# Optimization experiments

Hardware: AMD Instinct MI355X
Metric: run time of the kernel (lower is better)

The kernel has to match this reference:

```python
import jax, jax.numpy as jnp
from jax import lax

D_MODEL = 2048
BATCH = 2
SEQ = 4096
DEPTH = 1
DEC_BATCH = 8
DEC_SEQ = 4
PAST_LEN = 16384

HEAD_DIM = 128
MIX_WIDTH = D_MODEL
CONV_CH = D_MODEL // 4
ATTN_WIDTH = MIX_WIDTH - CONV_CH
N_ATTN_HEADS = ATTN_WIDTH // HEAD_DIM
DILATION_GROUPS = ((128, 1), (512, 4), (2048, 16))
HEADS_PER_GROUP = N_ATTN_HEADS // len(DILATION_GROUPS)
CONV_K = 31
FFN_HIDDEN = ((8 * D_MODEL + 2) // 3 + 255) // 256 * 256
ROPE_THETA = 10000.0
DEEPNORM_ALPHA = (2.0 * DEPTH) ** 0.25
DEEPNORM_BETA = (8.0 * DEPTH) ** -0.25
LN_EPS = 1e-5
Q_BLOCK = 128
ATTN_SCALE = HEAD_DIM ** -0.5
W_IN_COLS = 3 * ATTN_WIDTH + 2 * CONV_CH
SPLITS = (ATTN_WIDTH, 2 * ATTN_WIDTH, 3 * ATTN_WIDTH, 3 * ATTN_WIDTH + CONV_CH)


def _layer_norm(x, g, b):
    xf = x.astype(jnp.float32)
    mu = jnp.mean(xf, axis=-1, keepdims=True)
    var = jnp.mean(jnp.square(xf - mu), axis=-1, keepdims=True)
    return ((xf - mu) * lax.rsqrt(var + LN_EPS) * g.astype(jnp.float32) + b.astype(jnp.float32)).astype(x.dtype)


def _rope(x, pos):
    half = HEAD_DIM // 2
    inv = ROPE_THETA ** (-jnp.arange(half, dtype=jnp.float32) / half)
    ang = pos.astype(jnp.float32)[:, None] * inv[None, :]
    cos = jnp.cos(ang)[:, None, :]
    sin = jnp.sin(ang)[:, None, :]
    x1 = x[..., :half].astype(jnp.float32)
    x2 = x[..., half:].astype(jnp.float32)
    return jnp.concatenate([x1 * cos - x2 * sin, x2 * cos + x1 * sin], axis=-1).astype(x.dtype)


def _attend(s, v, spec):
    m = jnp.max(s, axis=-1, keepdims=True)
    e = jnp.exp(s - m)
    den = jnp.sum(e, axis=-1, keepdims=True)
    out = jnp.einsum(spec, (e / den).astype(v.dtype), v)
    lse = (m + jnp.log(den))[..., 0]
    return out, lse


def _dilated_prompt(q, k, v, window, dilation):
    B, S, H, Dh = q.shape
    L = S // dilation
    nk = window // dilation
    n_blk = -(-L // Q_BLOCK)
    Lp = n_blk * Q_BLOCK

    def to_classes(t):
        return t.reshape(B, L, dilation, H, Dh).transpose(0, 2, 1, 3, 4)

    qb = jnp.pad(to_classes(q), ((0, 0), (0, 0), (0, Lp - L), (0, 0), (0, 0)))
    qb = qb.reshape(B, dilation, n_blk, Q_BLOCK, H, Dh)
    kpad = ((0, 0), (0, 0), (nk, Lp - L), (0, 0), (0, 0))
    kc = jnp.pad(to_classes(k), kpad)
    vc = jnp.pad(to_classes(v), kpad)
    blk = jnp.arange(n_blk)[:, None]
    idx = blk * Q_BLOCK + jnp.arange(Q_BLOCK + nk)[None, :]
    kb = kc[:, :, idx]
    vb = vc[:, :, idx]
    s = jnp.einsum('brnqhe,brnkhe->brnhqk', qb, kb).astype(jnp.float32) * ATTN_SCALE
    qq = jnp.arange(Q_BLOCK)[:, None]
    kk = jnp.arange(Q_BLOCK + nk)[None, :]
    dist = qq - kk + nk
    kidx = blk[:, :, None] * Q_BLOCK + kk[None] - nk
    valid = (dist >= 0)[None] & (dist <= nk)[None] & (kidx >= 0)
    s = jnp.where(valid[None, None, :, None], s, -jnp.inf)
    out, lse = _attend(s, vb, 'brnhqk,brnkhe->brnqhe')
    out = out.reshape(B, dilation, Lp, H, Dh)[:, :, :L].transpose(0, 2, 1, 3, 4).reshape(B, S, H, Dh)
    lse = lse.transpose(0, 1, 2, 4, 3).reshape(B, dilation, Lp, H)[:, :, :L]
    lse = lse.transpose(0, 2, 1, 3).reshape(B, S, H)
    return out, lse


def _dilated_sample(q, k_hist, v_hist, window, dilation):
    B, T, H, Dh = q.shape
    buf = k_hist.shape[1] - T
    nk = window // dilation
    idx = buf + jnp.arange(T)[:, None] - dilation * jnp.arange(nk + 1)[None, :]
    valid = idx >= 0
    idx = jnp.maximum(idx, 0)
    kg = k_hist[:, idx]
    vg = v_hist[:, idx]
    s = jnp.einsum('bthe,btjhe->bhtj', q, kg).astype(jnp.float32) * ATTN_SCALE
    s = jnp.where(valid[None, None], s, -jnp.inf)
    out, lse = _attend(s, vg, 'bhtj,btjhe->bthe')
    return out, lse.transpose(0, 2, 1)


def _layer(x, pos, kv_bufs, conv_buf, w_in, w_out, conv_w, conv_b, conv_ln_g, conv_ln_b,
           ln1_g, ln1_b, w_gate, w_up, w_down, ln2_g, ln2_b):
    B, T, _ = x.shape
    h = jnp.einsum('btd,de->bte', x, w_in)
    q, k, v, a, g = jnp.split(h, SPLITS, axis=-1)
    q = _rope(q.reshape(B, T, N_ATTN_HEADS, HEAD_DIM), pos)
    k = _rope(k.reshape(B, T, N_ATTN_HEADS, HEAD_DIM), pos)
    v = v.reshape(B, T, N_ATTN_HEADS, HEAD_DIM)

    outs, lses, new_kv = [], [], []
    for gi, (window, dilation) in enumerate(DILATION_GROUPS):
        hs = slice(gi * HEADS_PER_GROUP, (gi + 1) * HEADS_PER_GROUP)
        qg, kg, vg = q[:, :, hs], k[:, :, hs], v[:, :, hs]
        kv_new = jnp.stack([kg, vg], axis=2)
        if kv_bufs is None:
            o, l = _dilated_prompt(qg, kg, vg, window, dilation)
            keep = min(window, T)
            new_kv.append(kv_new[:, T - keep:])
        else:
            kv_hist = jnp.concatenate([kv_bufs[gi], kv_new], axis=1)
            o, l = _dilated_sample(qg, kv_hist[:, :, 0], kv_hist[:, :, 1], window, dilation)
            new_kv.append(kv_hist[:, T:])
        outs.append(o)
        lses.append(l)
    alpha = jax.nn.softmax(jnp.stack(lses, axis=0), axis=0)
    attn = jnp.concatenate([o * alpha[i][..., None].astype(o.dtype) for i, o in enumerate(outs)], axis=2)
    attn = attn.reshape(B, T, ATTN_WIDTH)

    u = a * jax.nn.sigmoid(g)
    if conv_buf is None:
        conv_buf = jnp.zeros((B, CONV_K - 1, CONV_CH), u.dtype)
    u_hist = jnp.concatenate([conv_buf, u], axis=1)
    c = lax.conv_general_dilated(u_hist, conv_w[:, None, :].astype(u.dtype), (1,), 'VALID',
                                 dimension_numbers=('NWC', 'WIO', 'NWC'),
                                 feature_group_count=CONV_CH) + conv_b
    c = jax.nn.silu(_layer_norm(c, conv_ln_g, conv_ln_b))
    new_conv = u_hist[:, -(CONV_K - 1):]

    mix = jnp.einsum('bte,ed->btd', jnp.concatenate([attn, c], axis=-1), w_out)
    x1 = _layer_norm(DEEPNORM_ALPHA * x + mix, ln1_g, ln1_b)
    f = jax.nn.silu(jnp.einsum('btd,df->btf', x1, w_gate)) * jnp.einsum('btd,df->btf', x1, w_up)
    f = jnp.einsum('btf,fd->btd', f, w_down)
    x2 = _layer_norm(DEEPNORM_ALPHA * x1 + f, ln2_g, ln2_b)
    return x2, new_kv, new_conv


def setup_inputs(seed: int = 0) -> dict:
    key = jax.random.key(seed)
    ks = jax.random.split(key, 20)
    f32 = jnp.float32
    nrm = lambda k, shape: jax.random.normal(k, shape, f32)
    bufs = [min(w, PAST_LEN) for (w, _) in DILATION_GROUPS]
    kv_shape = lambda n: (DEPTH, DEC_BATCH, n, 2, HEADS_PER_GROUP, HEAD_DIM)
    col_scale = jnp.concatenate([jnp.ones((2 * ATTN_WIDTH,), f32),
                                 jnp.full((ATTN_WIDTH + CONV_CH,), DEEPNORM_BETA, f32),
                                 jnp.ones((CONV_CH,), f32)])
    return {
        'x_prompt': nrm(ks[0], (BATCH, SEQ, D_MODEL)),
        'x_sample': nrm(ks[1], (DEC_BATCH, DEC_SEQ, D_MODEL)),
        'cache_kv_w128': nrm(ks[2], kv_shape(bufs[0])),
        'cache_kv_w512': nrm(ks[3], kv_shape(bufs[1])),
        'cache_kv_w2048': nrm(ks[4], kv_shape(bufs[2])),
        'state_conv': 0.5 * nrm(ks[5], (DEPTH, DEC_BATCH, CONV_K - 1, CONV_CH)),
        'w_in': nrm(ks[6], (DEPTH, D_MODEL, W_IN_COLS)) * D_MODEL ** -0.5 * col_scale,
        'w_out': nrm(ks[7], (DEPTH, MIX_WIDTH, D_MODEL)) * MIX_WIDTH ** -0.5 * DEEPNORM_BETA,
        'conv_w': nrm(ks[8], (DEPTH, CONV_K, CONV_CH)) * CONV_K ** -0.5,
        'conv_b': 0.01 * nrm(ks[9], (DEPTH, CONV_CH)),
        'conv_ln_g': 1.0 + 0.01 * nrm(ks[10], (DEPTH, CONV_CH)),
        'conv_ln_b': 0.01 * nrm(ks[11], (DEPTH, CONV_CH)),
        'ln1_g': 1.0 + 0.01 * nrm(ks[12], (DEPTH, D_MODEL)),
        'ln1_b': 0.01 * nrm(ks[13], (DEPTH, D_MODEL)),
        'w_gate': nrm(ks[14], (DEPTH, D_MODEL, FFN_HIDDEN)) * D_MODEL ** -0.5 * DEEPNORM_BETA,
        'w_up': nrm(ks[15], (DEPTH, D_MODEL, FFN_HIDDEN)) * D_MODEL ** -0.5 * DEEPNORM_BETA,
        'w_down': nrm(ks[16], (DEPTH, FFN_HIDDEN, D_MODEL)) * FFN_HIDDEN ** -0.5 * DEEPNORM_BETA,
        'ln2_g': 1.0 + 0.01 * nrm(ks[17], (DEPTH, D_MODEL)),
        'ln2_b': 0.01 * nrm(ks[18], (DEPTH, D_MODEL)),
    }


def reference(x_prompt, x_sample, cache_kv_w128, cache_kv_w512, cache_kv_w2048, state_conv,
              w_in, w_out, conv_w, conv_b, conv_ln_g, conv_ln_b, ln1_g, ln1_b,
              w_gate, w_up, w_down, ln2_g, ln2_b):
    pos_p = jnp.arange(x_prompt.shape[1], dtype=jnp.int32)
    pos_s = PAST_LEN + jnp.arange(x_sample.shape[1], dtype=jnp.int32)
    xp, xs = x_prompt, x_sample
    kvp = [[], [], []]
    kvs = [[], [], []]
    convp, convs = [], []
    for l in range(DEPTH):
        params = (w_in[l], w_out[l], conv_w[l], conv_b[l], conv_ln_g[l], conv_ln_b[l],
                  ln1_g[l], ln1_b[l], w_gate[l], w_up[l], w_down[l], ln2_g[l], ln2_b[l])
        xp, nkv_p, nconv_p = _layer(xp, pos_p, None, None, *params)
        bufs = (cache_kv_w128[l], cache_kv_w512[l], cache_kv_w2048[l])
        xs, nkv_s, nconv_s = _layer(xs, pos_s, bufs, state_conv[l], *params)
        for gi in range(len(DILATION_GROUPS)):
            kvp[gi].append(nkv_p[gi])
            kvs[gi].append(nkv_s[gi])
        convp.append(nconv_p)
        convs.append(nconv_s)
    y_prompt, y_sample = xp, xs
    new_kv_w128_prompt = jnp.stack(kvp[0], axis=0)
    new_kv_w512_prompt = jnp.stack(kvp[1], axis=0)
    new_kv_w2048_prompt = jnp.stack(kvp[2], axis=0)
    new_conv_prompt = jnp.stack(convp, axis=0)
    new_kv_w128_sample = jnp.stack(kvs[0], axis=0)
    new_kv_w512_sample = jnp.stack(kvs[1], axis=0)
    new_kv_w2048_sample = jnp.stack(kvs[2], axis=0)
    new_conv_sample = jnp.stack(convs, axis=0)
    return (y_prompt, y_sample, new_kv_w128_prompt, new_kv_w512_prompt, new_kv_w2048_prompt, new_conv_prompt,
            new_kv_w128_sample, new_kv_w512_sample, new_kv_w2048_sample, new_conv_sample)
```

## Files before the change

### kernel.hip

```cpp
#include <hip/hip_runtime.h>
#include <hip/hip_cooperative_groups.h>
#include <cstdio>
namespace cg = cooperative_groups;

#define LAS __attribute__((address_space(3)))
typedef unsigned short bf16_t;
typedef short bf16x8 __attribute__((ext_vector_type(8)));
typedef short bf16x4 __attribute__((ext_vector_type(4)));
typedef float f32x4 __attribute__((ext_vector_type(4)));
typedef unsigned u32x4 __attribute__((ext_vector_type(4)));
typedef unsigned u32x2 __attribute__((ext_vector_type(2)));

constexpr int DM = 2048, SEQ = 4096, MP = 8192, MS = 32, MT = MP + MS, MPAD = 8448;
constexpr int AW = 1536, CCH = 512, NIN = 5632, FH = 5632;
constexpr float ALPHA = 1.189207115002721f;
constexpr float LN_EPS = 1e-5f;
constexpr float QSCALE = 0.08838834764831845f * 1.4426950408889634f;

constexpr size_t O_KVP0 = (size_t)MT * DM;
constexpr size_t O_KVP1 = O_KVP0 + 2 * 128 * 1024;
constexpr size_t O_KVP2 = O_KVP1 + 2 * 512 * 1024;
constexpr size_t O_CONVP = O_KVP2 + 2 * 2048 * 1024;
constexpr size_t O_KVS0 = O_CONVP + 2 * 30 * 512;
constexpr size_t O_KVS1 = O_KVS0 + 8 * 128 * 1024;
// ... 315 lines not shown
    __device__ __forceinline__ void operator()(const f32x4 (&acc)[2][2][4][2], const Unit& u, int wr, int wc, int fr, int fq) const {
#pragma unroll
        for (int ai = 0; ai < 2; ++ai)
#pragma unroll
            for (int m = 0; m < 4; ++m) {
                const int r = u.pm * 256 + ai * 128 + wr * 64 + m * 16 + fr;
                const int col = 128 * u.pn + 32 * wc + 8 * fq;
                f32x4 h0, h1;
#pragma unroll
                for (int e = 0; e < 4; ++e) {
                    const float g0 = acc[ai][0][m][0][e], g1 = acc[ai][0][m][1][e];
                    h0[e] = g0 * fast_sigmoid(g0) * acc[ai][1][m][0][e]; h1[e] = g1 * fast_sigmoid(g1) * acc[ai][1][m][1][e];
                }
                *(u32x4*)(H + (size_t)r * FH + col) = pack8(h0, h1);
            }
    }
};
struct EpiNull {
    float* Z;
    __device__ __forceinline__ void operator()(const f32x4 (&acc)[2][2][4][2], const Unit& u, int wr, int wc, int fr, int fq) const {
        float s = 0.f;
#pragma unroll
        for (int ai = 0; ai < 2; ++ai)
#pragma unroll
            for (int bj = 0; bj < 2; ++bj)
#pragma unroll
                for (int m = 0; m < 4; ++m)
#pragma unroll
                    for (int n = 0; n < 2; ++n) s += acc[ai][bj][m][n][0] + acc[ai][bj][m][n][1] + acc[ai][bj][m][n][2] + acc[ai][bj][m][n][3];
        if (s != s) Z[threadIdx.x] = s;
    }
};
struct EpiDown {
    const bf16_t* X1; float* Y;
    __device__ __forceinline__ void operator()(const f32x4 (&acc)[2][2][4][2], const Unit& u, int wr, int wc, int fr, int fq) const {
#pragma unroll
        for (int ai = 0; ai < 2; ++ai)
#pragma unroll
            for (int m = 0; m < 4; ++m) {
                const int r = u.pm * 256 + ai * 128 + wr * 64 + m * 16 + fr;
#pragma unroll
                for (int bj = 0; bj < 2; ++bj) {
                    const size_t o = (size_t)r * DM + u.pn * 256 + bj * 128 + wc * 32 + 8 * fq;
                    const u32x4 xv = *(const u32x4*)(X1 + o);
                    f32x4 z0, z1;
#pragma unroll
                    for (int k = 0; k < 2; ++k) { z0[2 * k] = __uint_as_float(xv[k] << 16); z0[2 * k + 1] = __uint_as_float(xv[k] & 0xffff0000u); z1[2 * k] = __uint_as_float(xv[2 + k] << 16); z1[2 * k + 1] = __uint_as_float(xv[2 + k] & 0xffff0000u); }
                    *(f32x4*)(Y + o) = z0 * ALPHA + acc[ai][bj][m][0]; *(f32x4*)(Y + o + 4) = z1 * ALPHA + acc[ai][bj][m][1];
                }
            }
    }
};

template <int KSTEPS, bool DST_BF16>
__device__ __forceinline__ void skinny_gemm(LAS unsigned char* lds, const bf16_t* A, const bf16_t* Bt, const bf16_t* resid, void* dst) {
    constexpr int K = 8 * 32 * KSTEPS;
    const int tid = threadIdx.x, w = tid >> 6, lane = tid & 63, fr = lane & 15, fq = lane >> 4;
    for (int item = blockIdx.x; item < 256; item += gridDim.x) {
        const int rh = item & 1, cb = item >> 1;
        const bf16_t* ap = A + (size_t)(rh * 16 + fr) * K + w * (32 * KSTEPS) + 8 * fq;
        const bf16_t* bp = Bt + (size_t)(cb * 16 + fr) * K + w * (32 * KSTEPS) + 8 * fq;
        f32x4 acc = {0.f, 0.f, 0.f, 0.f};
#pragma unroll (KSTEPS > 11 ? 11 : KSTEPS)
        for (int s = 0; s < KSTEPS; ++s) { const bf16x8 a = *(const bf16x8*)(ap + 32 * s), bb = *(const bf16x8*)(bp + 32 * s); acc = __builtin_amdgcn_mfma_f32_16x16x32_bf16(bb, a, acc, 0, 0, 0); }
        *(LAS f32x4*)(lds + (w * 64 + lane) * 16) = acc;
        __syncthreads();
        if (w == 0) {
            f32x4 sum = *(const LAS f32x4*)(lds + lane * 16);
#pragma unroll
            for (int ww = 1; ww < 8; ++ww) sum = sum + *(const LAS f32x4*)(lds + (ww * 64 + lane) * 16);
            const int slot = cb * 16 + 4 * fq, col = (slot & ~31) + perm8(slot & 31);
            const size_t o = (size_t)(rh * 16 + fr) * DM + col;
            const u32x2 xv = *(const u32x2*)(resid + o);
            f32x4 z; z[0] = __uint_as_float(xv[0] << 16); z[1] = __uint_as_float(xv[0] & 0xffff0000u); z[2] = __uint_as_float(xv[1] << 16); z[3] = __uint_as_float(xv[1] & 0xffff0000u);
            z = z * ALPHA + sum;
            if (DST_BF16) *(u32x2*)((bf16_t*)dst + o) = pack4(z); else *(f32x4*)((float*)dst + o) = z;
        }
        __syncthreads();
    }
}

__device__ __forceinline__ int src_col_in(int np) {
    const int pn = np >> 8, bj = (np >> 7) & 1, s = np & 127;
    if (pn < 12) { const int wc = s >> 5, n = (s >> 4) & 1, q4 = s & 15; return (2 * pn + bj) * 128 + 64 * n + 16 * wc + q4; }
    if (pn < 18) return (2 * pn + bj) * 128 + (s & ~31) + perm8(s & 31);
    return (bj ? 5120 : 4608) + 128 * (pn - 18) + (s & ~31) + perm8(s & 31);
}
__device__ __forceinline__ void cvt_unit(const float* W, int ldw, int K, int srccol, bf16_t* Bt, int nrow, int k0, int oct) {
    const float* src = W + (size_t)(k0 + 8 * oct) * ldw + srccol;
    f32x4 v[8];
#pragma unroll
    for (int j = 0; j < 8; ++j) v[j] = *(const f32x4*)(src + (size_t)j * ldw);
#pragma unroll
    for (int e = 0; e < 4; ++e) {
        u32x4 o; o.x = cvt_pk_bf16(v[0][e], v[1][e]); o.y = cvt_pk_bf16(v[2][e], v[3][e]); o.z = cvt_pk_bf16(v[4][e], v[5][e]); o.w = cvt_pk_bf16(v[6][e], v[7][e]);
        *(u32x4*)(Bt + (size_t)(nrow + e) * K + k0 + 8 * oct) = o;
    }
}
constexpr int NB_IN = NIN / 32, NB_OUT = DM / 32, NB_GU = 2 * FH / 32, NB_D = DM / 32;
constexpr int U_IN = NB_IN * (DM / 64), U_OUT = NB_OUT * (DM / 64), U_GU = NB_GU * (DM / 64), U_D = NB_D * (FH / 64);
__device__ __forceinline__ void cvt_range(const Params& p, int u0, int u1, int gw, int NW) {
    unsigned char* ws = p.ws;
    const int lane = threadIdx.x & 63, grp = lane >> 3, oct = lane & 7;
    for (int it = u0 + gw; it < u1; it += NW) {
        int r = it;
        if (r < U_IN) { const int nb = r % NB_IN, kb = r / NB_IN, np = nb * 32 + 4 * grp; cvt_unit(p.w_in, NIN, DM, src_col_in(np), (bf16_t*)(ws + WS_WIN), np, kb * 64, oct); continue; }
        r -= U_IN;
        if (r < U_OUT) { const int nb = r % NB_OUT, kb = r / NB_OUT, np = nb * 32 + 4 * grp; cvt_unit(p.w_out, DM, DM, (np & ~31) + perm8(np & 31), (bf16_t*)(ws + WS_WOUT), np, kb * 64, oct); continue; }
        r -= U_OUT;
        if (r < U_GU) { const int nb = r % NB_GU, kb = r / NB_GU, np = nb * 32 + 4 * grp, pn = np >> 8, bj = (np >> 7) & 1, sl = np & 127;
            cvt_unit(bj ? p.w_up : p.w_gate, FH, DM, 128 * pn + (sl & ~31) + perm8(sl & 31), (bf16_t*)(ws + WS_WGU), np, kb * 64, oct); continue; }
        r -= U_GU;
        { const int nb = r % NB_D, kb = r / NB_D, np = nb * 32 + 4 * grp; cvt_unit(p.w_down, DM, FH, (np & ~31) + perm8(np & 31), (bf16_t*)(ws + WS_WD), np, kb * 64, oct); }
    }
}
__device__ __forceinline__ void copy_rows(const f32x4* src, f32x4* dst, size_t per_b, size_t bstride, size_t soff, size_t gt, size_t gs) {
    const size_t n = 8 * per_b;
    for (size_t i0 = gt; i0 < n; i0 += 8 * gs) {
        f32x4 v[8];
#pragma unroll
        for (int u = 0; u < 8; ++u) { const size_t i = i0 + (size_t)u * gs; if (i < n) { const size_t b = i / per_b, o = i - b * per_b; v[u] = __builtin_nontemporal_load(src + b * bstride + soff + o); } }
#pragma unroll
        for (int u = 0; u < 8; ++u) { const size_t i = i0 + (size_t)u * gs; if (i < n) { const size_t b = i / per_b, o = i - b * per_b; __builtin_nontemporal_store(v[u], dst + b * bstride + o); } }
    }
}
__device__ __forceinline__ void copy_caches(const Params& p, size_t gt, size_t gs) {
    copy_rows((const f32x4*)p.c2, (f32x4*)(p.out + O_KVS2), (size_t)(2048 - 4) * 256, (size_t)2048 * 256, 4 * 256, gt, gs);
    copy_rows((const f32x4*)p.c1, (f32x4*)(p.out + O_KVS1), (size_t)(512 - 4) * 256, (size_t)512 * 256, 4 * 256, gt, gs);
    copy_rows((const f32x4*)p.c0, (f32x4*)(p.out + O_KVS0), (size_t)(128 - 4) * 256, (size_t)128 * 256, 4 * 256, gt, gs);
    copy_rows((const f32x4*)p.sconv, (f32x4*)(p.out + O_CONVS), (size_t)26 * 128, (size_t)30 * 128, 4 * 128, gt, gs);
}
__device__ __forceinline__ void phase_convert(const Params& p, LAS unsigned char* lds) {
    const int tid = threadIdx.x, G = gridDim.x, bid = blockIdx.x;
    unsigned char* ws = p.ws;
    { bf16_t* Xb = (bf16_t*)(ws + WS_XB);
      for (size_t i = (size_t)bid * 512 + tid; i < (size_t)MT * DM / 8; i += (size_t)G * 512) {
          const size_t e = i * 8; const float* src = e < (size_t)MP * DM ? p.xp + e : p.xs + (e - (size_t)MP * DM);
          const f32x4 a = *(const f32x4*)src, b = *(const f32x4*)(src + 4);
          *(u32x4*)(Xb + e) = pack8(a, b); } }
    { float* rope = (float*)(ws + WS_ROPE);
      for (int i = bid * 512 + tid; i < 4100 * 64; i += G * 512) {
          const int pr = i >> 6, k = i & 63; const double pos = pr < 4096 ? (double)pr : (double)(16384 + pr - 4096);
          const double inv = exp2(-(double)k * (13.287712379549449 / 64.0));
          double sn, cs; sincos(pos * inv, &sn, &cs);
          rope[2 * i] = (float)cs; rope[2 * i + 1] = (float)sn; } }
    { const int gw = bid * 8 + (tid >> 6), NW = G * 8;
      cvt_range(p, 0, U_IN, gw, NW);
      cvt_range(p, U_IN + U_OUT, U_IN + U_OUT + U_GU, gw, NW); }
}

constexpr int MIXPROBE = 0;
__device__ __forceinline__ unsigned off_b(unsigned row, unsigned ch) { return 256u * row + 16u * (ch ^ (((row & 3) << 2) | ((row >> 2) & 3))); }

__device__ __forceinline__ void attn_prompt_item(const Params& p, LAS unsigned char* lds, int item) {
    const int tid = threadIdx.x, w = tid >> 6, lane = tid & 63, fr = lane & 15, fq = lane >> 4;
    const int blk = item & 31, hs = (item >> 5) & 3, g = (item >> 7) % 3, b = item / 384;
    const int dsh = 2 * g, d = 1 << dsh, rcls = blk & (d - 1), n = blk >> dsh, head = g * 4 + hs;
    const bf16_t* Qb = (const bf16_t*)(p.ws + WS_Q); const bf16_t* Kb = (const bf16_t*)(p.ws + WS_K); const bf16_t* Vb = (const bf16_t*)(p.ws + WS_V);
    bf16_t* AO = (bf16_t*)(p.ws + WS_AO); float* LSE = (float*)(p.ws + WS_LSE);
    {
        const int ch = tid & 15, r0 = tid >> 4;
        u32x4 kv[8], vv[8];
#pragma unroll
        for (int i = 0; i < 8; ++i) {
            const int row = r0 + 32 * i, j = 128 * (n - 1) + row;
            kv[i] = (u32x4){0u, 0u, 0u, 0u}; vv[i] = kv[i];
            if (j >= 0) { const size_t gi = ((size_t)(b * SEQ + j * d + rcls)) * AW + head * 128 + ch * 8; kv[i] = *(const u32x4*)(Kb + gi); vv[i] = *(const u32x4*)(Vb + gi); }
        }
#pragma unroll
        for (int i = 0; i < 8; ++i) { const int row = r0 + 32 * i; *(LAS u32x4*)(lds + off_b(row, ch)) = kv[i]; *(LAS u32x4*)(lds + 65536 + off_b(row, ch)) = vv[i]; }
    }
    const int qi = 16 * w + fr;
    const size_t qrow = (size_t)(b * SEQ + (128 * n + qi) * d + rcls);
    bf16x8 qf[4];
#pragma unroll
    for (int ks = 0; ks < 4; ++ks) qf[ks] = *(const bf16x8*)(Qb + qrow * AW + head * 128 + 32 * ks + 8 * fq);
    __syncthreads();
    f32x4 s[9];
#pragma unroll
    for (int tt = 0; tt < 9; ++tt) {
        const int T = w + tt; s[tt] = (f32x4){0.f, 0.f, 0.f, 0.f};
#pragma unroll
        for (int ks = 0; ks < 4; ++ks) { const bf16x8 kf = *(const LAS bf16x8*)(lds + off_b(16 * T + fr, 4 * ks + fq)); s[tt] = __builtin_amdgcn_mfma_f32_16x16x32_bf16(kf, qf[ks], s[tt], 0, 0, 0); }
    }
    const int kmin = n == 0 ? 128 : 0;
    float mx = -3.0e38f;
#pragma unroll
    for (int tt = 0; tt < 9; ++tt)
#pragma unroll
        for (int e = 0; e < 4; ++e) { const int kk = 16 * (w + tt) + 4 * fq + e; const bool ok = kk >= qi && kk <= qi + 128 && kk >= kmin; s[tt][e] = ok ? s[tt][e] : -3.0e38f; mx = fmaxf(mx, s[tt][e]); }
    mx = fmaxf(mx, __shfl_xor(mx, 16)); mx = fmaxf(mx, __shfl_xor(mx, 32));
    float den = 0.f;
#pragma unroll
    for (int tt = 0; tt < 9; ++tt)
#pragma unroll
        for (int e = 0; e < 4; ++e) { const float pv = __builtin_amdgcn_exp2f(s[tt][e] - mx); s[tt][e] = pv; den += pv; }
    den += __shfl_xor(den, 16); den += __shfl_xor(den, 32);
    f32x4 o[8];
#pragma unroll
    for (int dt = 0; dt < 8; ++dt) o[dt] = (f32x4){0.f, 0.f, 0.f, 0.f};
    const int q4 = (lane & 15) >> 2, p4 = lane & 3;
#pragma unroll
    for (int ku = 0; ku < 5; ++ku) {
        const int T0 = w + 2 * ku, T1 = ku < 4 ? T0 + 1 : T0;
        union { bf16x8 v; unsigned u[4]; } pf;
        pf.u[0] = cvt_pk_bf16(s[2 * ku][0], s[2 * ku][1]); pf.u[1] = cvt_pk_bf16(s[2 * ku][2], s[2 * ku][3]);
        if (ku < 4) { pf.u[2] = cvt_pk_bf16(s[2 * ku + 1][0], s[2 * ku + 1][1]); pf.u[3] = cvt_pk_bf16(s[2 * ku + 1][2], s[2 * ku + 1][3]); } else { pf.u[2] = 0u; pf.u[3] = 0u; }
#pragma unroll
        for (int dt = 0; dt < 8; ++dt) {
            union { bf16x8 v; bf16x4 h[2]; } vf;
            vf.h[0] = __builtin_amdgcn_ds_read_tr16_b64_v4i16((LAS bf16x4*)(lds + 65536 + off_b(16 * T0 + 4 * fq + q4, 2 * dt + (p4 >> 1)) + 8 * (p4 & 1)));
            vf.h[1] = __builtin_amdgcn_ds_read_tr16_b64_v4i16((LAS bf16x4*)(lds + 65536 + off_b(16 * T1 + 4 * fq + q4, 2 * dt + (p4 >> 1)) + 8 * (p4 & 1)));
            o[dt] = __builtin_amdgcn_mfma_f32_16x16x32_bf16(vf.v, pf.v, o[dt], 0, 0, 0);
        }
    }
    const float rden = 1.0f / den;
    bf16_t* orow = AO + qrow * DM + head * 128 + 4 * fq;
#pragma unroll
    for (int dt = 0; dt < 8; ++dt) *(u32x2*)(orow + 16 * dt) = pack4(o[dt] * rden);
    if (fq == 0) LSE[qrow * 12 + head] = mx + __builtin_amdgcn_logf(den);
    __syncthreads();
}

__device__ __forceinline__ void attn_sample_item(const Params& p, LAS unsigned char* lds, int item) {
    const int tid = threadIdx.x;
    const int hs = item & 3, g = (item >> 2) % 3, b = item / 12, d = 1 << (2 * g), buf = 128 * d, head = g * 4 + hs;
    const float* cache = g == 0 ? p.c0 : (g == 1 ? p.c1 : p.c2);
    const float* okv = p.out + (g == 0 ? O_KVS0 : (g == 1 ? O_KVS1 : O_KVS2));
    LAS float* qs = (LAS float*)lds;
    LAS float* sc = qs + 512;
    LAS float* st = sc + 4 * 132;
    LAS float* part = st + 8;
    const bf16_t* Qb = (const bf16_t*)(p.ws + WS_Q);
    { const int t = tid >> 7, j = tid & 127; qs[tid] = bf2f(Qb[((size_t)MP + b * 4 + t) * AW + head * 128 + j]); }
    __syncthreads();
    {
        const int sub = tid & 3;
#pragma unroll
        for (int ps = 0; ps < 5; ++ps) {
            const int pi = ps * 128 + (tid >> 2);
            const bool act = pi < 516;
            const int t = act ? pi / 129 : 0, jj = act ? pi % 129 : 0;
            const int idx = buf + t - d * jj;
            const float* kr = (idx < buf ? cache + ((size_t)(b * buf + idx)) * 1024 : okv + ((size_t)(b * buf + idx - 4)) * 1024) + hs * 128 + 32 * sub;
            f32x4 kv[8];
#pragma unroll
            for (int c = 0; c < 8; ++c) kv[c] = *(const f32x4*)(kr + 4 * c);
            float dot = 0.f;
#pragma unroll
            for (int c = 0; c < 8; ++c) { const LAS float* qq = qs + t * 128 + 32 * sub + 4 * c; dot += kv[c][0] * qq[0] + kv[c][1] * qq[1] + kv[c][2] * qq[2] + kv[c][3] * qq[3]; }
            dot += __shfl_xor(dot, 1); dot += __shfl_xor(dot, 2);
            if (act && sub == 0) sc[t * 132 + jj] = dot;
        }
    }
// ... 54 lines not shown
        for (int t = 0; t < 32; ++t) { const int j = rr - t; if (j >= 0 && j <= 30) acc[t] += wgt[j] * uv; }
    }
    LAS float* ct = (LAS float*)lds;
#pragma unroll
    for (int t = 0; t < 32; ++t) ct[t * CCH + ch] = acc[t];
    __syncthreads();
    {
        const int w = tid >> 6, lane = tid & 63;
        bf16_t* AO = (bf16_t*)(p.ws + WS_AO);
        const int ntok = samp ? 4 : 32;
        for (int tt = 0; tt < 4; ++tt) {
            const int t = 4 * w + tt;
            if (t < ntok) {
                float x[8]; float sm = 0.f;
#pragma unroll
                for (int i = 0; i < 8; ++i) { x[i] = ct[t * CCH + lane + 64 * i]; sm += x[i]; }
                const float mean = wave_sum(sm) * (1.0f / CCH); float s2 = 0.f;
#pragma unroll
                for (int i = 0; i < 8; ++i) { x[i] -= mean; s2 += x[i] * x[i]; }
                const float rstd = rsqrtf(wave_sum(s2) * (1.0f / CCH) + LN_EPS);
                const size_t row = samp ? (size_t)MP + b * 4 + t : (size_t)b * SEQ + t0 + t;
#pragma unroll
                for (int i = 0; i < 8; ++i) { const int c = lane + 64 * i; float y = x[i] * rstd * p.cln_g[c] + p.cln_b[c]; y = y * fast_sigmoid(y);
                    AO[row * DM + AW + c] = (bf16_t)(cvt_pk_bf16(y, 0.f) & 0xffffu); }
            }
        }
    }
    __syncthreads();
}

__device__ __forceinline__ void phase_mixers(const Params& p, LAS unsigned char* lds) {
    constexpr int N_AP = 2 * 3 * 4 * 32, N_AS = 8 * 12, N_CV = 256 + 8;
    const int G = gridDim.x;
    for (int it = blockIdx.x; it < N_AP; it += G) attn_prompt_item(p, lds, it);
    if constexpr (MIXPROBE == 1) { for (int it = blockIdx.x; it < N_AP; it += G) attn_prompt_item(p, lds, it); }
    for (int it = (blockIdx.x + N_AS) % G; it < N_AS; it += G) attn_sample_item(p, lds, it);
    if constexpr (MIXPROBE == 2) { for (int it = (blockIdx.x + N_AS) % G; it < N_AS; it += G) attn_sample_item(p, lds, it); }
    for (int it = blockIdx.x; it < N_CV; it += G) conv_item(p, lds, it);
    if constexpr (MIXPROBE == 3) { for (int it = blockIdx.x; it < N_CV; it += G) conv_item(p, lds, it); }
}

__device__ __forceinline__ void phase_alpha(const Params& p) {
    bf16_t* AO = (bf16_t*)(p.ws + WS_AO); const float* LSE = (const float*)(p.ws + WS_LSE);
    for (size_t i = (size_t)blockIdx.x * 512 + threadIdx.x; i < (size_t)MT * 12 * 16; i += (size_t)gridDim.x * 512) {
        const int c = (int)(i & 15), s = (int)((i >> 4) % 12); const size_t row = i / 192;
        const int g = s >> 2, hs = s & 3;
        const float l0 = LSE[row * 12 + hs], l1 = LSE[row * 12 + 4 + hs], l2 = LSE[row * 12 + 8 + hs];
        const float mx = fmaxf(l0, fmaxf(l1, l2));
        const float e0 = __builtin_amdgcn_exp2f(l0 - mx), e1 = __builtin_amdgcn_exp2f(l1 - mx), e2 = __builtin_amdgcn_exp2f(l2 - mx);
        const float al = (g == 0 ? e0 : (g == 1 ? e1 : e2)) / (e0 + e1 + e2);
        u32x4* ptr = (u32x4*)(AO + row * DM + s * 128 + c * 8);
        u32x4 v = *ptr;
#pragma unroll
        for (int k = 0; k < 4; ++k) { const float lo = __uint_as_float(v[k] << 16) * al, hi = __uint_as_float(v[k] & 0xffff0000u) * al; v[k] = cvt_pk_bf16(lo, hi); }
        *ptr = v;
    }
}

__device__ __forceinline__ void phase_ln(const float* src, float* dstf, bf16_t* dstb, const float* gam, const float* bet) {
    const int lane = threadIdx.x & 63, gw = blockIdx.x * 8 + (threadIdx.x >> 6), NW = gridDim.x * 8;
    f32x4 gv[8], bv[8];
#pragma unroll
    for (int j = 0; j < 8; ++j) { gv[j] = *(const f32x4*)(gam + 4 * lane + 256 * j); bv[j] = *(const f32x4*)(bet + 4 * lane + 256 * j); }
    for (int r = gw; r < MT; r += NW) {
        const float* xr = src + (size_t)r * DM + 4 * lane;
        f32x4 v[8]; float sm = 0.f;
#pragma unroll
        for (int j = 0; j < 8; ++j) { v[j] = *(const f32x4*)(xr + 256 * j); sm += (v[j][0] + v[j][1]) + (v[j][2] + v[j][3]); }
        const float mean = wave_sum(sm) * (1.0f / DM); float s2 = 0.f;
#pragma unroll
        for (int j = 0; j < 8; ++j) { v[j] = v[j] - mean; s2 += (v[j][0] * v[j][0] + v[j][1] * v[j][1]) + (v[j][2] * v[j][2] + v[j][3] * v[j][3]); }
        const float rstd = rsqrtf(wave_sum(s2) * (1.0f / DM) + LN_EPS);
#pragma unroll
        for (int j = 0; j < 8; ++j) {
            const f32x4 y = v[j] * rstd * gv[j] + bv[j];
            if (dstf) *(f32x4*)(dstf + (size_t)r * DM + 4 * lane + 256 * j) = y;
            if (dstb) *(u32x2*)(dstb + (size_t)r * DM + 4 * lane + 256 * j) = pack4(y);
        }
    }
}

__device__ __forceinline__ void phase_ln_bf16(bf16_t* X, const float* gam, const float* bet) {
    const int lane = threadIdx.x & 63, gw = blockIdx.x * 8 + (threadIdx.x >> 6), NW = gridDim.x * 8;
    for (int r = gw; r < MT; r += NW) {
        bf16_t* xr = X + (size_t)r * DM + 8 * lane;
        float v[32]; float sm = 0.f;
#pragma unroll
        for (int j = 0; j < 4; ++j) { const u32x4 q = *(const u32x4*)(xr + 512 * j);
#pragma unroll
            for (int k = 0; k < 4; ++k) { v[8 * j + 2 * k] = __uint_as_float(q[k] << 16); v[8 * j + 2 * k + 1] = __uint_as_float(q[k] & 0xffff0000u); sm += v[8 * j + 2 * k] + v[8 * j + 2 * k + 1]; } }
        const float mean = wave_sum(sm) * (1.0f / DM); float s2 = 0.f;
#pragma unroll
        for (int i = 0; i < 32; ++i) { v[i] -= mean; s2 += v[i] * v[i]; }
        const float rstd = rsqrtf(wave_sum(s2) * (1.0f / DM) + LN_EPS);
#pragma unroll
        for (int j = 0; j < 4; ++j) {
            const f32x4 g0 = *(const f32x4*)(gam + 8 * lane + 512 * j), g1 = *(const f32x4*)(gam + 8 * lane + 512 * j + 4), b0 = *(const f32x4*)(bet + 8 * lane + 512 * j), b1 = *(const f32x4*)(bet + 8 * lane + 512 * j + 4);
            f32x4 y0, y1;
#pragma unroll
            for (int k = 0; k < 4; ++k) { y0[k] = v[8 * j + k] * rstd * g0[k] + b0[k]; y1[k] = v[8 * j + 4 + k] * rstd * g1[k] + b1[k]; }
            *(u32x4*)(xr + 512 * j) = pack8(y0, y1);
        }
    }
}

constexpr int REP0 = 1, REP2 = 1, REPG = 1, PROBE_NULLGU = 0, REPMASK = 0, NSYNC_PROBE = 0;
template <int MASK>
__global__ void __launch_bounds__(512, 2) fwd_kernel(Params p) {
    extern __shared__ __attribute__((aligned(16))) unsigned char shm[];
    LAS unsigned char* lds = (LAS unsigned char*)shm;
    unsigned char* ws = p.ws;
    __shared__ uint4 xb_words;
    if (threadIdx.x == 0) xb_words = make_uint4(0u, 0u, 0u, 0u);
    __syncthreads();
    const XcdBarrier xb = xcd_barrier_post((unsigned*)(ws + WS_BAR), (volatile LAS unsigned*)&xb_words);
    if (p.out == nullptr) cg::this_grid().sync();
#define GSYNC() xcd_barrier(xb)
#define PH(k) if constexpr ((MASK >> (k)) & 1)
#define SYNC(k) if constexpr (((MASK >> (k)) & 1) && (MASK & ((1 << (k)) - 1))) GSYNC();
    PH(0) for (int rep = 0; rep < REP0; ++rep) { phase_convert(p, lds); if (rep + 1 < REP0) GSYNC(); }
    SYNC(1)
    PH(1) { Gemm g{(const bf16_t*)(ws + WS_XB), (const bf16_t*)(ws + WS_WIN), MPAD, NIN, DM}; StaticOrder S; S.init(MPAD, NIN, gridDim.x, blockIdx.x);
            EpiIn E{(bf16_t*)(ws + WS_Q), (bf16_t*)(ws + WS_K), (bf16_t*)(ws + WS_V), (float*)(ws + WS_U), (const float*)(ws + WS_ROPE), p.out};
            gemm_phase(lds, g, S, E); if constexpr ((REPMASK >> 1) & 1) { GSYNC(); gemm_phase(lds, g, S, E); }
            { const int ntile = (MPAD / 256) * (NIN / 256), G = gridDim.x, full = ntile % G;
              if (full != 0 && (int)blockIdx.x >= full) { const int gw = ((int)blockIdx.x - full) * 8 + (threadIdx.x >> 6), NW = (G - full) * 8;
                  cvt_range(p, U_IN, U_IN + U_OUT, gw, NW); cvt_range(p, U_IN + U_OUT + U_GU, U_IN + U_OUT + U_GU + U_D, gw, NW); }
              else if (full == 0) { const int gw = blockIdx.x * 8 + (threadIdx.x >> 6), NW = G * 8; cvt_range(p, U_IN, U_IN + U_OUT, gw, NW); cvt_range(p, U_IN + U_OUT + U_GU, U_IN + U_OUT + U_GU + U_D, gw, NW); } } }
    SYNC(2)
    PH(2) { phase_mixers(p, lds); if constexpr (REP2 == 2) { GSYNC(); phase_mixers(p, lds); } }
    SYNC(3)
    PH(3) phase_alpha(p);
    SYNC(4)
    PH(4) { skinny_gemm<8, true>(lds, (const bf16_t*)(ws + WS_AO) + (size_t)MP * DM, (const bf16_t*)(ws + WS_WOUT), (const bf16_t*)(ws + WS_XB) + (size_t)MP * DM, (bf16_t*)(ws + WS_Z1) + (size_t)MP * DM);
            Gemm g{(const bf16_t*)(ws + WS_AO), (const bf16_t*)(ws + WS_WOUT), MP, DM, DM}; StaticOrder S; S.init(MP, DM, gridDim.x, blockIdx.x);
            EpiOut E{(const bf16_t*)(ws + WS_XB), (bf16_t*)(ws + WS_Z1)}; gemm_phase(lds, g, S, E); if constexpr ((REPMASK >> 4) & 1) { GSYNC(); gemm_phase(lds, g, S, E); } }
    SYNC(5)
    PH(5) phase_ln_bf16((bf16_t*)(ws + WS_Z1), p.ln1_g, p.ln1_b);
    SYNC(6)
    PH(6) { Gemm g{(const bf16_t*)(ws + WS_Z1), (const bf16_t*)(ws + WS_WGU), MPAD, 2 * FH, DM}; StaticOrder S; S.init(MPAD, 2 * FH, gridDim.x, blockIdx.x);
            if constexpr (PROBE_NULLGU) { EpiNull EN{(float*)(ws + WS_LSE)}; gemm_phase(lds, g, S, EN); GSYNC(); }
            EpiGU E{(bf16_t*)(ws + WS_H)}; gemm_phase(lds, g, S, E); if constexpr ((REPMASK >> 6) & 1) { GSYNC(); gemm_phase(lds, g, S, E); }
            { const int ntile = (MPAD / 256) * (2 * FH / 256), G = gridDim.x, full = ntile % G;
              if (full != 0 && (int)blockIdx.x >= full) copy_caches(p, (size_t)((int)blockIdx.x - full) * 512 + threadIdx.x, (size_t)(G - full) * 512);
              else if (full == 0) copy_caches(p, (size_t)blockIdx.x * 512 + threadIdx.x, (size_t)G * 512); } }
    SYNC(7)
    PH(7) { skinny_gemm<22, false>(lds, (const bf16_t*)(ws + WS_H) + (size_t)MP * FH, (const bf16_t*)(ws + WS_WD), (const bf16_t*)(ws + WS_Z1) + (size_t)MP * DM, p.out + (size_t)MP * DM);
            Gemm g{(const bf16_t*)(ws + WS_H), (const bf16_t*)(ws + WS_WD), MP, DM, FH}; StaticOrder S; S.init(MP, DM, gridDim.x, blockIdx.x);
            EpiDown E{(const bf16_t*)(ws + WS_Z1), p.out}; gemm_phase(lds, g, S, E); if constexpr ((REPMASK >> 7) & 1) { GSYNC(); gemm_phase(lds, g, S, E); } }
    SYNC(8)
    PH(8) phase_ln(p.out, p.out, nullptr, p.ln2_g, p.ln2_b);
    if constexpr (NSYNC_PROBE > 0) { for (int i = 0; i < NSYNC_PROBE; ++i) GSYNC(); }
#undef PH
#undef SYNC
}

#ifndef N_LAUNCH_MODE
#define N_LAUNCH_MODE 1
#endif
template <int MASK> static void launch_plain(const Params& p, int grid, hipStream_t stream) {
    static bool attr = false;
    if (!attr) { (void)hipFuncSetAttribute((const void*)fwd_kernel<MASK>, hipFuncAttributeMaxDynamicSharedMemorySize, STAGE_BYTES); attr = true; }
    hipLaunchKernelGGL(fwd_kernel<MASK>, dim3(grid), dim3(512), STAGE_BYTES, stream, p);
}
extern "C" void kernel_launch(void* const* d_in, const int* in_sizes, int n_in, void* d_out, int out_size, void* d_ws, size_t ws_size, hipStream_t stream) {
    static int grid = 0;
    if (grid == 0) {
        if (n_in != 19 || (size_t)out_size != O_END || ws_size < WS_END) { fprintf(stderr, "kernel_launch: unexpected shapes: n_in %d out %d ws %zu (need %zu)\n", n_in, out_size, ws_size, (size_t)WS_END); grid = -1; return; }
        int dev = 0, cus = 0, per_cu = 0;
        (void)hipGetDevice(&dev); (void)hipDeviceGetAttribute(&cus, hipDeviceAttributeMultiprocessorCount, dev);
#if N_LAUNCH_MODE == 1
        if (hipFuncSetAttribute((const void*)fwd_kernel<0x1FF>, hipFuncAttributeMaxDynamicSharedMemorySize, STAGE_BYTES) != hipSuccess) { fprintf(stderr, "kernel_launch: hipFuncSetAttribute failed\n"); grid = -1; return; }
        if (hipOccupancyMaxActiveBlocksPerMultiprocessor(&per_cu, (const void*)fwd_kernel<0x1FF>, 512, STAGE_BYTES) != hipSuccess || per_cu < 1) { fprintf(stderr, "kernel_launch: occupancy query failed (%d)\n", per_cu); (void)hipGetLastError(); }
#endif
        grid = cus;
        fprintf(stderr, "kernel_launch: grid %d (per_cu %d)\n", grid, per_cu);
    }
    if (grid < 0) return;
    Params p{};
    p.xp = (const float*)d_in[0]; p.xs = (const float*)d_in[1]; p.c0 = (const float*)d_in[2]; p.c1 = (const float*)d_in[3]; p.c2 = (const float*)d_in[4]; p.sconv = (const float*)d_in[5];
    p.w_in = (const float*)d_in[6]; p.w_out = (const float*)d_in[7]; p.conv_w = (const float*)d_in[8]; p.conv_b = (const float*)d_in[9]; p.cln_g = (const float*)d_in[10]; p.cln_b = (const float*)d_in[11];
    p.ln1_g = (const float*)d_in[12]; p.ln1_b = (const float*)d_in[13]; p.w_gate = (const float*)d_in[14]; p.w_up = (const float*)d_in[15]; p.w_down = (const float*)d_in[16]; p.ln2_g = (const float*)d_in[17]; p.ln2_b = (const float*)d_in[18];
    p.out = (float*)d_out; p.ws = (unsigned char*)d_ws;
#if N_LAUNCH_MODE == 1
// ... 10 lines not shown
```

Baseline: 1.015 ms.

## Prefetch attention tiles, move conv to alpha phase, store down-proj residual in bf16

The prompt attention loop now software-pipelines the next item's K/V global loads behind the current item's compute, and uses an XCD-aware item order when the grid is 256. The conv mixer moves from the mixer phase into the alpha phase to balance work between phases. The down-projection epilogue writes a bf16 pre-norm sum to workspace instead of fp32 to the output, and the final LayerNorm reads bf16 and writes fp32 output with nontemporal stores. Weight conversion and input casting use nontemporal loads. This lowers memory traffic and latency at the cost of extra rounding of the pre-LN2 residual to bf16 and higher register use in the attention loop.

Result: faster. 994.6 us (-2.0%).

```diff
diff --git a/kernel.hip b/kernel.hip
--- a/kernel.hip
+++ b/kernel.hip
@@ -371,7 +371,7 @@
     }
 };
 struct EpiDown {
-    const bf16_t* X1; float* Y;
+    const bf16_t* X1; bf16_t* Z;
     __device__ __forceinline__ void operator()(const f32x4 (&acc)[2][2][4][2], const Unit& u, int wr, int wc, int fr, int fq) const {
 #pragma unroll
         for (int ai = 0; ai < 2; ++ai)
@@ -385,7 +385,7 @@
                     f32x4 z0, z1;
 #pragma unroll
                     for (int k = 0; k < 2; ++k) { z0[2 * k] = __uint_as_float(xv[k] << 16); z0[2 * k + 1] = __uint_as_float(xv[k] & 0xffff0000u); z1[2 * k] = __uint_as_float(xv[2 + k] << 16); z1[2 * k + 1] = __uint_as_float(xv[2 + k] & 0xffff0000u); }
-                    *(f32x4*)(Y + o) = z0 * ALPHA + acc[ai][bj][m][0]; *(f32x4*)(Y + o + 4) = z1 * ALPHA + acc[ai][bj][m][1];
+                    *(u32x4*)(Z + o) = pack8(z0 * ALPHA + acc[ai][bj][m][0], z1 * ALPHA + acc[ai][bj][m][1]);
                 }
             }
     }
@@ -429,7 +429,7 @@
     const float* src = W + (size_t)(k0 + 8 * oct) * ldw + srccol;
     f32x4 v[8];
 #pragma unroll
-    for (int j = 0; j < 8; ++j) v[j] = *(const f32x4*)(src + (size_t)j * ldw);
+    for (int j = 0; j < 8; ++j) v[j] = __builtin_nontemporal_load((const f32x4*)(src + (size_t)j * ldw));
 #pragma unroll
     for (int e = 0; e < 4; ++e) {
         u32x4 o; o.x = cvt_pk_bf16(v[0][e], v[1][e]); o.y = cvt_pk_bf16(v[2][e], v[3][e]); o.z = cvt_pk_bf16(v[4][e], v[5][e]); o.w = cvt_pk_bf16(v[6][e], v[7][e]);
@@ -475,7 +475,7 @@
     { bf16_t* Xb = (bf16_t*)(ws + WS_XB);
       for (size_t i = (size_t)bid * 512 + tid; i < (size_t)MT * DM / 8; i += (size_t)G * 512) {
           const size_t e = i * 8; const float* src = e < (size_t)MP * DM ? p.xp + e : p.xs + (e - (size_t)MP * DM);
-          const f32x4 a = *(const f32x4*)src, b = *(const f32x4*)(src + 4);
+          const f32x4 a = __builtin_nontemporal_load((const f32x4*)src), b = __builtin_nontemporal_load((const f32x4*)(src + 4));
           *(u32x4*)(Xb + e) = pack8(a, b); } }
     { float* rope = (float*)(ws + WS_ROPE);
       for (int i = bid * 512 + tid; i < 4100 * 64; i += G * 512) {
@@ -491,74 +491,95 @@
 constexpr int MIXPROBE = 0;
 __device__ __forceinline__ unsigned off_b(unsigned row, unsigned ch) { return 256u * row + 16u * (ch ^ (((row & 3) << 2) | ((row >> 2) & 3))); }
 
-__device__ __forceinline__ void attn_prompt_item(const Params& p, LAS unsigned char* lds, int item) {
-    const int tid = threadIdx.x, w = tid >> 6, lane = tid & 63, fr = lane & 15, fq = lane >> 4;
-    const int blk = item & 31, hs = (item >> 5) & 3, g = (item >> 7) % 3, b = item / 384;
-    const int dsh = 2 * g, d = 1 << dsh, rcls = blk & (d - 1), n = blk >> dsh, head = g * 4 + hs;
-    const bf16_t* Qb = (const bf16_t*)(p.ws + WS_Q); const bf16_t* Kb = (const bf16_t*)(p.ws + WS_K); const bf16_t* Vb = (const bf16_t*)(p.ws + WS_V);
+struct APItem { int b, d, rcls, n, head; };
+__device__ __forceinline__ APItem ap_decode(int item) {
+    APItem I; const int blk = item & 31, hs = (item >> 5) & 3, g = (item >> 7) % 3; I.b = item / 384;
+    const int dsh = 2 * g; I.d = 1 << dsh; I.rcls = blk & (I.d - 1); I.n = blk >> dsh; I.head = g * 4 + hs; return I;
+}
+__device__ __forceinline__ void ap_load(const Params& p, const APItem& I, u32x4 (&kv)[8], u32x4 (&vv)[8]) {
+    const int tid = threadIdx.x, ch = tid & 15, r0 = tid >> 4;
+    const bf16_t* Kb = (const bf16_t*)(p.ws + WS_K); const bf16_t* Vb = (const bf16_t*)(p.ws + WS_V);
+#pragma unroll
+    for (int i = 0; i < 8; ++i) {
+        const int row = r0 + 32 * i, j = 128 * (I.n - 1) + row;
+        kv[i] = (u32x4){0u, 0u, 0u, 0u}; vv[i] = kv[i];
+        if (j >= 0) { const size_t gi = ((size_t)(I.b * SEQ + j * I.d + I.rcls)) * AW + I.head * 128 + ch * 8; kv[i] = *(const u32x4*)(Kb + gi); vv[i] = *(const u32x4*)(Vb + gi); }
+    }
+}
+__device__ __forceinline__ void attn_prompt_loop(const Params& p, LAS unsigned char* lds, int n_items) {
+    const int tid = threadIdx.x, w = tid >> 6, lane = tid & 63, fr = lane & 15, fq = lane >> 4, G = gridDim.x;
     bf16_t* AO = (bf16_t*)(p.ws + WS_AO); float* LSE = (float*)(p.ws + WS_LSE);
-    {
-        const int ch = tid & 15, r0 = tid >> 4;
-        u32x4 kv[8], vv[8];
-#pragma unroll
-        for (int i = 0; i < 8; ++i) {
-            const int row = r0 + 32 * i, j = 128 * (n - 1) + row;
-            kv[i] = (u32x4){0u, 0u, 0u, 0u}; vv[i] = kv[i];
-            if (j >= 0) { const size_t gi = ((size_t)(b * SEQ + j * d + rcls)) * AW + head * 128 + ch * 8; kv[i] = *(const u32x4*)(Kb + gi); vv[i] = *(const u32x4*)(Vb + gi); }
-        }
-#pragma unroll
-        for (int i = 0; i < 8; ++i) { const int row = r0 + 32 * i; *(LAS u32x4*)(lds + off_b(row, ch)) = kv[i]; *(LAS u32x4*)(lds + 65536 + off_b(row, ch)) = vv[i]; }
-    }
-    const int qi = 16 * w + fr;
-    const size_t qrow = (size_t)(b * SEQ + (128 * n + qi) * d + rcls);
-    bf16x8 qf[4];
-#pragma unroll
-    for (int ks = 0; ks < 4; ++ks) qf[ks] = *(const bf16x8*)(Qb + qrow * AW + head * 128 + 32 * ks + 8 * fq);
-    __syncthreads();
-    f32x4 s[9];
-#pragma unroll
-    for (int tt = 0; tt < 9; ++tt) {
-        const int T = w + tt; s[tt] = (f32x4){0.f, 0.f, 0.f, 0.f};
-#pragma unroll
-        for (int ks = 0; ks < 4; ++ks) { const bf16x8 kf = *(const LAS bf16x8*)(lds + off_b(16 * T + fr, 4 * ks + fq)); s[tt] = __builtin_amdgcn_mfma_f32_16x16x32_bf16(kf, qf[ks], s[tt], 0, 0, 0); }
-    }
-    const int kmin = n == 0 ? 128 : 0;
-    float mx = -3.0e38f;
-#pragma unroll
-    for (int tt = 0; tt < 9; ++tt)
-#pragma unroll
-        for (int e = 0; e < 4; ++e) { const int kk = 16 * (w + tt) + 4 * fq + e; const bool ok = kk >= qi && kk <= qi + 128 && kk >= kmin; s[tt][e] = ok ? s[tt][e] : -3.0e38f; mx = fmaxf(mx, s[tt][e]); }
-    mx = fmaxf(mx, __shfl_xor(mx, 16)); mx = fmaxf(mx, __shfl_xor(mx, 32));
-    float den = 0.f;
-#pragma unroll
-    for (int tt = 0; tt < 9; ++tt)
-#pragma unroll
-        for (int e = 0; e < 4; ++e) { const float pv = __builtin_amdgcn_exp2f(s[tt][e] - mx); s[tt][e] = pv; den += pv; }
-    den += __shfl_xor(den, 16); den += __shfl_xor(den, 32);
-    f32x4 o[8];
-#pragma unroll
-    for (int dt = 0; dt < 8; ++dt) o[dt] = (f32x4){0.f, 0.f, 0.f, 0.f};
-    const int q4 = (lane & 15) >> 2, p4 = lane & 3;
-#pragma unroll
-    for (int ku = 0; ku < 5; ++ku) {
-        const int T0 = w + 2 * ku, T1 = ku < 4 ? T0 + 1 : T0;
-        union { bf16x8 v; unsigned u[4]; } pf;
-        pf.u[0] = cvt_pk_bf16(s[2 * ku][0], s[2 * ku][1]); pf.u[1] = cvt_pk_bf16(s[2 * ku][2], s[2 * ku][3]);
-        if (ku < 4) { pf.u[2] = cvt_pk_bf16(s[2 * ku + 1][0], s[2 * ku + 1][1]); pf.u[3] = cvt_pk_bf16(s[2 * ku + 1][2], s[2 * ku + 1][3]); } else { pf.u[2] = 0u; pf.u[3] = 0u; }
-#pragma unroll
-        for (int dt = 0; dt < 8; ++dt) {
-            union { bf16x8 v; bf16x4 h[2]; } vf;
-            vf.h[0] = __builtin_amdgcn_ds_read_tr16_b64_v4i16((LAS bf16x4*)(lds + 65536 + off_b(16 * T0 + 4 * fq + q4, 2 * dt + (p4 >> 1)) + 8 * (p4 & 1)));
-            vf.h[1] = __builtin_amdgcn_ds_read_tr16_b64_v4i16((LAS bf16x4*)(lds + 65536 + off_b(16 * T1 + 4 * fq + q4, 2 * dt + (p4 >> 1)) + 8 * (p4 & 1)));
-            o[dt] = __builtin_amdgcn_mfma_f32_16x16x32_bf16(vf.v, pf.v, o[dt], 0, 0, 0);
-        }
-    }
-    const float rden = 1.0f / den;
-    bf16_t* orow = AO + qrow * DM + head * 128 + 4 * fq;
-#pragma unroll
-    for (int dt = 0; dt < 8; ++dt) *(u32x2*)(orow + 16 * dt) = pack4(o[dt] * rden);
-    if (fq == 0) LSE[qrow * 12 + head] = mx + __builtin_amdgcn_logf(den);
-    __syncthreads();
+    const bool xl = (G == 256);
+    int rho = 0;
+    int it = xl ? ((int)(blockIdx.x & 7)) * 32 + (int)(blockIdx.x >> 3) : (int)blockIdx.x;
+    if (it >= n_items) return;
+    u32x4 kv[8], vv[8];
+    APItem I = ap_decode(it);
+    ap_load(p, I, kv, vv);
+    const bf16_t* Qb = (const bf16_t*)(p.ws + WS_Q);
+    for (;;) {
+        {
+            const int ch = tid & 15, r0 = tid >> 4;
+#pragma unroll
+            for (int i = 0; i < 8; ++i) { const int row = r0 + 32 * i; *(LAS u32x4*)(lds + off_b(row, ch)) = kv[i]; *(LAS u32x4*)(lds + 65536 + off_b(row, ch)) = vv[i]; }
+        }
+        const APItem C = I;
+        const int qi = 16 * w + fr;
+        const size_t qrow = (size_t)(C.b * SEQ + (128 * C.n + qi) * C.d + C.rcls);
+        bf16x8 qf[4];
+#pragma unroll
+        for (int ks = 0; ks < 4; ++ks) qf[ks] = *(const bf16x8*)(Qb + qrow * AW + C.head * 128 + 32 * ks + 8 * fq);
+        __syncthreads();
+        ++rho;
+        const int nit = xl ? (rho * 8 + (int)(blockIdx.x & 7)) * 32 + (int)(blockIdx.x >> 3) : it + G; const bool more = nit < n_items;
+        if (more) { I = ap_decode(nit); ap_load(p, I, kv, vv); }
+        f32x4 s[9];
+#pragma unroll
+        for (int tt = 0; tt < 9; ++tt) {
+            const int T = w + tt; s[tt] = (f32x4){0.f, 0.f, 0.f, 0.f};
+#pragma unroll
+            for (int ks = 0; ks < 4; ++ks) { const bf16x8 kf = *(const LAS bf16x8*)(lds + off_b(16 * T + fr, 4 * ks + fq)); s[tt] = __builtin_amdgcn_mfma_f32_16x16x32_bf16(kf, qf[ks], s[tt], 0, 0, 0); }
+        }
+        const int kmin = C.n == 0 ? 128 : 0;
+        float mx = -3.0e38f;
+#pragma unroll
+        for (int tt = 0; tt < 9; ++tt)
+#pragma unroll
+            for (int e = 0; e < 4; ++e) { const int kk = 16 * (w + tt) + 4 * fq + e; const bool ok = kk >= qi && kk <= qi + 128 && kk >= kmin; s[tt][e] = ok ? s[tt][e] : -3.0e38f; mx = fmaxf(mx, s[tt][e]); }
+        mx = fmaxf(mx, __shfl_xor(mx, 16)); mx = fmaxf(mx, __shfl_xor(mx, 32));
+        float den = 0.f;
+#pragma unroll
+        for (int tt = 0; tt < 9; ++tt)
+#pragma unroll
+            for (int e = 0; e < 4; ++e) { const float pv = __builtin_amdgcn_exp2f(s[tt][e] - mx); s[tt][e] = pv; den += pv; }
+        den += __shfl_xor(den, 16); den += __shfl_xor(den, 32);
+        f32x4 o[8];
+#pragma unroll
+        for (int dt = 0; dt < 8; ++dt) o[dt] = (f32x4){0.f, 0.f, 0.f, 0.f};
+        const int q4 = (lane & 15) >> 2, p4 = lane & 3;
+#pragma unroll
+        for (int ku = 0; ku < 5; ++ku) {
+            const int T0 = w + 2 * ku, T1 = ku < 4 ? T0 + 1 : T0;
+            union { bf16x8 v; unsigned u[4]; } pf;
+            pf.u[0] = cvt_pk_bf16(s[2 * ku][0], s[2 * ku][1]); pf.u[1] = cvt_pk_bf16(s[2 * ku][2], s[2 * ku][3]);
+            if (ku < 4) { pf.u[2] = cvt_pk_bf16(s[2 * ku + 1][0], s[2 * ku + 1][1]); pf.u[3] = cvt_pk_bf16(s[2 * ku + 1][2], s[2 * ku + 1][3]); } else { pf.u[2] = 0u; pf.u[3] = 0u; }
+#pragma unroll
+            for (int dt = 0; dt < 8; ++dt) {
+                union { bf16x8 v; bf16x4 h[2]; } vf;
+                vf.h[0] = __builtin_amdgcn_ds_read_tr16_b64_v4i16((LAS bf16x4*)(lds + 65536 + off_b(16 * T0 + 4 * fq + q4, 2 * dt + (p4 >> 1)) + 8 * (p4 & 1)));
+                vf.h[1] = __builtin_amdgcn_ds_read_tr16_b64_v4i16((LAS bf16x4*)(lds + 65536 + off_b(16 * T1 + 4 * fq + q4, 2 * dt + (p4 >> 1)) + 8 * (p4 & 1)));
+                o[dt] = __builtin_amdgcn_mfma_f32_16x16x32_bf16(vf.v, pf.v, o[dt], 0, 0, 0);
+            }
+        }
+        const float rden = 1.0f / den;
+        bf16_t* orow = AO + qrow * DM + C.head * 128 + 4 * fq;
+#pragma unroll
+        for (int dt = 0; dt < 8; ++dt) *(u32x2*)(orow + 16 * dt) = pack4(o[dt] * rden);
+        if (fq == 0) LSE[qrow * 12 + C.head] = mx + __builtin_amdgcn_logf(den);
+        __syncthreads();
+        if (!more) break;
+        it = nit;
+    }
 }
 
 __device__ __forceinline__ void attn_sample_item(const Params& p, LAS unsigned char* lds, int item) {
@@ -679,12 +700,10 @@
 __device__ __forceinline__ void phase_mixers(const Params& p, LAS unsigned char* lds) {
     constexpr int N_AP = 2 * 3 * 4 * 32, N_AS = 8 * 12, N_CV = 256 + 8;
     const int G = gridDim.x;
-    for (int it = blockIdx.x; it < N_AP; it += G) attn_prompt_item(p, lds, it);
-    if constexpr (MIXPROBE == 1) { for (int it = blockIdx.x; it < N_AP; it += G) attn_prompt_item(p, lds, it); }
+    attn_prompt_loop(p, lds, N_AP);
     for (int it = (blockIdx.x + N_AS) % G; it < N_AS; it += G) attn_sample_item(p, lds, it);
     if constexpr (MIXPROBE == 2) { for (int it = (blockIdx.x + N_AS) % G; it < N_AS; it += G) attn_sample_item(p, lds, it); }
-    for (int it = blockIdx.x; it < N_CV; it += G) conv_item(p, lds, it);
-    if constexpr (MIXPROBE == 3) { for (int it = blockIdx.x; it < N_CV; it += G) conv_item(p, lds, it); }
+
 }
 
 __device__ __forceinline__ void phase_alpha(const Params& p) {
@@ -727,7 +746,7 @@
     }
 }
 
-__device__ __forceinline__ void phase_ln_bf16(bf16_t* X, const float* gam, const float* bet) {
+__device__ __forceinline__ void phase_ln_bf16(bf16_t* X, float* yout, const float* gam, const float* bet) {
     const int lane = threadIdx.x & 63, gw = blockIdx.x * 8 + (threadIdx.x >> 6), NW = gridDim.x * 8;
     for (int r = gw; r < MT; r += NW) {
         bf16_t* xr = X + (size_t)r * DM + 8 * lane;
@@ -746,7 +765,8 @@
             f32x4 y0, y1;
 #pragma unroll
             for (int k = 0; k < 4; ++k) { y0[k] = v[8 * j + k] * rstd * g0[k] + b0[k]; y1[k] = v[8 * j + 4 + k] * rstd * g1[k] + b1[k]; }
-            *(u32x4*)(xr + 512 * j) = pack8(y0, y1);
+            if (yout) { float* yr = yout + (size_t)r * DM + 8 * lane + 512 * j; __builtin_nontemporal_store(y0, (f32x4*)yr); __builtin_nontemporal_store(y1, (f32x4*)(yr + 4)); }
+            else *(u32x4*)(xr + 512 * j) = pack8(y0, y1);
         }
     }
 }
@@ -777,13 +797,13 @@
     SYNC(2)
     PH(2) { phase_mixers(p, lds); if constexpr (REP2 == 2) { GSYNC(); phase_mixers(p, lds); } }
     SYNC(3)
-    PH(3) phase_alpha(p);
+    PH(3) { for (int it = blockIdx.x; it < 256 + 8; it += gridDim.x) conv_item(p, lds, it); phase_alpha(p); }
     SYNC(4)
     PH(4) { skinny_gemm<8, true>(lds, (const bf16_t*)(ws + WS_AO) + (size_t)MP * DM, (const bf16_t*)(ws + WS_WOUT), (const bf16_t*)(ws + WS_XB) + (size_t)MP * DM, (bf16_t*)(ws + WS_Z1) + (size_t)MP * DM);
             Gemm g{(const bf16_t*)(ws + WS_AO), (const bf16_t*)(ws + WS_WOUT), MP, DM, DM}; StaticOrder S; S.init(MP, DM, gridDim.x, blockIdx.x);
             EpiOut E{(const bf16_t*)(ws + WS_XB), (bf16_t*)(ws + WS_Z1)}; gemm_phase(lds, g, S, E); if constexpr ((REPMASK >> 4) & 1) { GSYNC(); gemm_phase(lds, g, S, E); } }
     SYNC(5)
-    PH(5) phase_ln_bf16((bf16_t*)(ws + WS_Z1), p.ln1_g, p.ln1_b);
+    PH(5) phase_ln_bf16((bf16_t*)(ws + WS_Z1), nullptr, p.ln1_g, p.ln1_b);
     SYNC(6)
     PH(6) { Gemm g{(const bf16_t*)(ws + WS_Z1), (const bf16_t*)(ws + WS_WGU), MPAD, 2 * FH, DM}; StaticOrder S; S.init(MPAD, 2 * FH, gridDim.x, blockIdx.x);
             if constexpr (PROBE_NULLGU) { EpiNull EN{(float*)(ws + WS_LSE)}; gemm_phase(lds, g, S, EN); GSYNC(); }
@@ -792,11 +812,11 @@
               if (full != 0 && (int)blockIdx.x >= full) copy_caches(p, (size_t)((int)blockIdx.x - full) * 512 + threadIdx.x, (size_t)(G - full) * 512);
               else if (full == 0) copy_caches(p, (size_t)blockIdx.x * 512 + threadIdx.x, (size_t)G * 512); } }
     SYNC(7)
-    PH(7) { skinny_gemm<22, false>(lds, (const bf16_t*)(ws + WS_H) + (size_t)MP * FH, (const bf16_t*)(ws + WS_WD), (const bf16_t*)(ws + WS_Z1) + (size_t)MP * DM, p.out + (size_t)MP * DM);
+    PH(7) { skinny_gemm<22, true>(lds, (const bf16_t*)(ws + WS_H) + (size_t)MP * FH, (const bf16_t*)(ws + WS_WD), (const bf16_t*)(ws + WS_Z1) + (size_t)MP * DM, (bf16_t*)(ws + WS_AO) + (size_t)MP * DM);
             Gemm g{(const bf16_t*)(ws + WS_H), (const bf16_t*)(ws + WS_WD), MP, DM, FH}; StaticOrder S; S.init(MP, DM, gridDim.x, blockIdx.x);
-            EpiDown E{(const bf16_t*)(ws + WS_Z1), p.out}; gemm_phase(lds, g, S, E); if constexpr ((REPMASK >> 7) & 1) { GSYNC(); gemm_phase(lds, g, S, E); } }
+            EpiDown E{(const bf16_t*)(ws + WS_Z1), (bf16_t*)(ws + WS_AO)}; gemm_phase(lds, g, S, E); if constexpr ((REPMASK >> 7) & 1) { GSYNC(); gemm_phase(lds, g, S, E); } }
     SYNC(8)
-    PH(8) phase_ln(p.out, p.out, nullptr, p.ln2_g, p.ln2_b);
+    PH(8) phase_ln_bf16((bf16_t*)(ws + WS_AO), p.out, p.ln2_g, p.ln2_b);
     if constexpr (NSYNC_PROBE > 0) { for (int i = 0; i < NSYNC_PROBE; ++i) GSYNC(); }
 #undef PH
 #undef SYNC
```
